# Performance work log

Hardware: AMD Instinct MI355X
Metric: run time of the kernel (lower is better)

The kernel has to match this reference:

```python
import math
import jax, jax.numpy as jnp
from jax import lax
import numpy as np

D_MODEL = 1024
BATCH = 1
SEQ = 16384
DEPTH = 4
DEC_BATCH = 8
DEC_SEQ = 2048

GRID_W = 64
HEAD_DIM = 64
A_HEADS = 4
A_KV_HEADS = 2
B_HEADS = 4
B_KV_HEADS = 2
WINDOW = 128
BAND_BLOCK = 128
C_HEADS = 4
C_NOPE = 64
C_ROPE = 32
C_V = 64
C_Q_LORA = 384
C_KV_LORA = 256
D_HEADS = 4
D_HEAD_DIM = 32
N_BRANCH = 4
BRANCH_W = 256
D_FF = 2816
Q_BLOCK = 128
ROPE_THETA = 10000.0
EPS = 1e-6
NEG_BIG = -1e30
PROJ_SIZES = (A_HEADS * HEAD_DIM, A_KV_HEADS * HEAD_DIM, A_KV_HEADS * HEAD_DIM,
              B_HEADS * HEAD_DIM, B_KV_HEADS * HEAD_DIM, B_KV_HEADS * HEAD_DIM,
              C_Q_LORA, C_KV_LORA, C_ROPE,
              2 * D_HEADS * D_HEAD_DIM, 2 * D_HEADS * D_HEAD_DIM, 2 * D_HEADS * D_HEAD_DIM,
              N_BRANCH * D_MODEL)
PROJ_COLS = sum(PROJ_SIZES)


def rms_norm(x, g):
    xf = x.astype(jnp.float32)
    y = xf * lax.rsqrt(jnp.mean(xf * xf, axis=-1, keepdims=True) + EPS)
    return (y * g.astype(jnp.float32)).astype(x.dtype)


def rope_cos_sin(pos, dim):
    inv = 1.0 / (ROPE_THETA ** (jnp.arange(0, dim, 2, dtype=jnp.float32) / dim))
    ang = pos[:, None] * inv[None, :]
    ang = jnp.concatenate([ang, ang], axis=-1)
    return jnp.cos(ang), jnp.sin(ang)


def rotate_half(x):
    x1, x2 = jnp.split(x, 2, axis=-1)
    return jnp.concatenate([-x2, x1], axis=-1)


def apply_rope(x, cos, sin):
    c = cos[:, None, :].astype(x.dtype)
    s = sin[:, None, :].astype(x.dtype)
    return x * c + rotate_half(x) * s


def axial_rope(x, row_cs, col_cs):
    half = x.shape[-1] // 2
    return jnp.concatenate([apply_rope(x[..., :half], *row_cs),
                            apply_rope(x[..., half:], *col_cs)], axis=-1)


def sweep_query_blocks(fn, q):
    b, s = q.shape[0], q.shape[1]
    nb = s // Q_BLOCK
    qb = jnp.moveaxis(q.reshape((b, nb, Q_BLOCK) + q.shape[2:]), 1, 0)
    out = jnp.moveaxis(lax.map(fn, qb), 0, 1)
    return out.reshape((b, s) + out.shape[3:])


def dense_gqa(q, k, v, scale):
    def block(qb):
        s = jnp.einsum('bqhgd,bkhd->bhgqk', qb, k).astype(jnp.float32) * scale
        p = jax.nn.softmax(s, axis=-1).astype(v.dtype)
        return jnp.einsum('bhgqk,bkhd->bqhgd', p, v)
    return sweep_query_blocks(block, q)


def banded_sink_gqa(q, k, v, sink, scale):
    b, s, hkv, g, d = q.shape
    nb = s // BAND_BLOCK
    qb = q.reshape(b, nb, BAND_BLOCK, hkv, g, d)
    pad = ((0, 0), (BAND_BLOCK, BAND_BLOCK), (0, 0), (0, 0))
    kp = jnp.pad(k, pad).reshape(b, nb + 2, BAND_BLOCK, hkv, d)
    vp = jnp.pad(v, pad).reshape(b, nb + 2, BAND_BLOCK, hkv, v.shape[-1])
    kw = jnp.concatenate([kp[:, :-2], kp[:, 1:-1], kp[:, 2:]], axis=2)
    vw = jnp.concatenate([vp[:, :-2], vp[:, 1:-1], vp[:, 2:]], axis=2)
    sc = jnp.einsum('bnqhgd,bnkhd->bnhgqk', qb, kw).astype(jnp.float32) * scale
    qpos = jnp.arange(BAND_BLOCK)[:, None]
    kpos = jnp.arange(3 * BAND_BLOCK)[None, :] - BAND_BLOCK
    in_window = jnp.abs(kpos - qpos) <= WINDOW
    abs_k = jnp.arange(nb)[:, None] * BAND_BLOCK + kpos
    in_range = (abs_k >= 0) & (abs_k < s)
    valid = in_window[None, :, :] & in_range[:, None, :]
    sc = jnp.where(valid[None, :, None, None, :, :], sc, NEG_BIG)
    sink_col = jnp.broadcast_to(sink.reshape(hkv, g)[None, None, :, :, None, None].astype(jnp.float32),
                                sc.shape[:-1] + (1,))
    p = jax.nn.softmax(jnp.concatenate([sc, sink_col], axis=-1), axis=-1)[..., :-1]
    o = jnp.einsum('bnhgqk,bnkhd->bnqhgd', p.astype(v.dtype), vw)
    return o.reshape(b, s, hkv, g, v.shape[-1])


def differential_attention(q, k, v, lam, scale):
    def block(qb):
        sc = jnp.einsum('bqhcd,bkhcd->bhcqk', qb, k).astype(jnp.float32) * scale
        p = jax.nn.softmax(sc, axis=-1)
        a = (p[:, :, 0] - lam * p[:, :, 1]).astype(v.dtype)
        return jnp.einsum('bhqk,bkhd->bqhd', a, v)
    return sweep_query_blocks(block, q)


def swiglu(x, wi, wo):
    gate, up = jnp.split(x @ wi, 2, axis=-1)
    return (jax.nn.silu(gate) * up) @ wo


def token_mixing(xn, w_in, a_qk_g, b_sink, c_q_g, c_kv_g, c_w_uq, c_w_ukv,
                 d_lam, d_sub_g, w_branch, w_out, lambda_init, ropes):
    row_cs, col_cs, rope64, rope32 = ropes
    b, s, _ = xn.shape
    proj = xn @ w_in
    offs = np.cumsum(PROJ_SIZES)[:-1].tolist()
    (aq, ak, av, bq, bk, bv, cq, ckv, ckpe, dq, dk, dv, gl) = jnp.split(proj, offs, axis=-1)

    aq = axial_rope(rms_norm(aq.reshape(b, s, A_HEADS, HEAD_DIM), a_qk_g[0]), row_cs, col_cs)
    ak = axial_rope(rms_norm(ak.reshape(b, s, A_KV_HEADS, HEAD_DIM), a_qk_g[1]), row_cs, col_cs)
    av = av.reshape(b, s, A_KV_HEADS, HEAD_DIM)
    oa = dense_gqa(aq.reshape(b, s, A_KV_HEADS, A_HEADS // A_KV_HEADS, HEAD_DIM), ak, av,
                   HEAD_DIM ** -0.5)

    bq = apply_rope(bq.reshape(b, s, B_HEADS, HEAD_DIM), *rope64)
    bk = apply_rope(bk.reshape(b, s, B_KV_HEADS, HEAD_DIM), *rope64)
    bv = bv.reshape(b, s, B_KV_HEADS, HEAD_DIM)
    ob = banded_sink_gqa(bq.reshape(b, s, B_KV_HEADS, B_HEADS // B_KV_HEADS, HEAD_DIM), bk, bv,
                         b_sink, HEAD_DIM ** -0.5)

    cqh = (rms_norm(cq, c_q_g) @ c_w_uq).reshape(b, s, C_HEADS, C_NOPE + C_ROPE)
    q_nope, q_pe = cqh[..., :C_NOPE], apply_rope(cqh[..., C_NOPE:], *rope32)
    kvh = (rms_norm(ckv, c_kv_g) @ c_w_ukv).reshape(b, s, C_HEADS, C_NOPE + C_V)
    k_nope, cv = kvh[..., :C_NOPE], kvh[..., C_NOPE:]
    k_pe = apply_rope(ckpe.reshape(b, s, 1, C_ROPE), *rope32)
    cq_full = jnp.concatenate([q_nope, q_pe], axis=-1)
    ck_full = jnp.concatenate([k_nope, jnp.broadcast_to(k_pe, (b, s, C_HEADS, C_ROPE))], axis=-1)
    oc = dense_gqa(cq_full[:, :, :, None, :], ck_full, cv, (C_NOPE + C_ROPE) ** -0.5)

    dq = apply_rope(dq.reshape(b, s, 2 * D_HEADS, D_HEAD_DIM), *rope32).reshape(b, s, D_HEADS, 2, D_HEAD_DIM)
    dk = apply_rope(dk.reshape(b, s, 2 * D_HEADS, D_HEAD_DIM), *rope32).reshape(b, s, D_HEADS, 2, D_HEAD_DIM)
    dv = dv.reshape(b, s, D_HEADS, 2 * D_HEAD_DIM)
    lf = d_lam.astype(jnp.float32)
    lam = jnp.exp(jnp.sum(lf[0] * lf[1])) - jnp.exp(jnp.sum(lf[2] * lf[3])) + lambda_init
    od = differential_attention(dq, dk, dv, lam, D_HEAD_DIM ** -0.5)
    od = rms_norm(od, d_sub_g) * (1.0 - lambda_init)

    branches = jnp.stack([oa.reshape(b, s, BRANCH_W), ob.reshape(b, s, BRANCH_W),
                          oc.reshape(b, s, BRANCH_W), od.reshape(b, s, BRANCH_W)], axis=2)
    gates = jax.nn.sigmoid(gl.reshape(b, s, N_BRANCH, D_MODEL))
    merged = jnp.sum(gates * jnp.einsum('bsnc,ncd->bsnd', branches, w_branch), axis=2)
    return merged @ w_out


def run_trunk(x, norm_g, w_in, a_qk_norm, b_sink, c_q_norm, c_kv_norm, c_w_uq, c_w_ukv,
              d_lambda, d_subln, w_branch, w_out, ffn_wi, ffn_wo):
    s = x.shape[1]
    rows = s // GRID_W
    row = jnp.repeat(jnp.arange(rows, dtype=jnp.float32), GRID_W)
    col = jnp.tile(jnp.arange(GRID_W, dtype=jnp.float32), rows)
    pos = jnp.arange(s, dtype=jnp.float32)
    ropes = (rope_cos_sin(row, HEAD_DIM // 2), rope_cos_sin(col, HEAD_DIM // 2),
             rope_cos_sin(pos, HEAD_DIM), rope_cos_sin(pos, C_ROPE))
    for l in range(DEPTH):
        g = norm_g[l]
        lambda_init = 0.8 - 0.6 * math.exp(-0.3 * l)
        x = x + 0.5 * rms_norm(swiglu(rms_norm(x, g[0]), ffn_wi[l, 0], ffn_wo[l, 0]), g[1])
        mix = token_mixing(rms_norm(x, g[2]), w_in[l], a_qk_norm[l], b_sink[l], c_q_norm[l],
                           c_kv_norm[l], c_w_uq[l], c_w_ukv[l], d_lambda[l], d_subln[l],
                           w_branch[l], w_out[l], lambda_init, ropes)
        x = x + rms_norm(mix, g[3])
        x = x + 0.5 * rms_norm(swiglu(rms_norm(x, g[4]), ffn_wi[l, 1], ffn_wo[l, 1]), g[5])
    return x


def setup_inputs(seed: int = 0) -> dict:
    key = jax.random.key(seed)
    ks = jax.random.split(key, 17)
    f32 = jnp.float32
    nrm = lambda k, shp, sc: jax.random.normal(k, shp, f32) * sc
    return {
        "x_prompt": nrm(ks[0], (BATCH, SEQ, D_MODEL), 1.0),
        "x_sample": nrm(ks[1], (DEC_BATCH, DEC_SEQ, D_MODEL), 1.0),
        "norm_g": 1.0 + nrm(ks[2], (DEPTH, 6, D_MODEL), 0.05),
        "w_in": nrm(ks[3], (DEPTH, D_MODEL, PROJ_COLS), D_MODEL ** -0.5),
        "a_qk_norm": 1.0 + nrm(ks[4], (DEPTH, 2, HEAD_DIM), 0.05),
        "b_sink": nrm(ks[5], (DEPTH, B_HEADS), 0.5),
        "c_q_norm": 1.0 + nrm(ks[6], (DEPTH, C_Q_LORA), 0.05),
        "c_kv_norm": 1.0 + nrm(ks[7], (DEPTH, C_KV_LORA), 0.05),
        "c_w_uq": nrm(ks[8], (DEPTH, C_Q_LORA, C_HEADS * (C_NOPE + C_ROPE)), C_Q_LORA ** -0.5),
        "c_w_ukv": nrm(ks[9], (DEPTH, C_KV_LORA, C_HEADS * (C_NOPE + C_V)), C_KV_LORA ** -0.5),
        "d_lambda": nrm(ks[10], (DEPTH, 4, D_HEAD_DIM), 0.1),
        "d_subln": 1.0 + nrm(ks[11], (DEPTH, 2 * D_HEAD_DIM), 0.05),
        "w_branch": nrm(ks[12], (DEPTH, N_BRANCH, BRANCH_W, D_MODEL), BRANCH_W ** -0.5),
        "w_out": nrm(ks[13], (DEPTH, D_MODEL, D_MODEL), D_MODEL ** -0.5),
        "ffn_wi": nrm(ks[14], (DEPTH, 2, D_MODEL, 2 * D_FF), D_MODEL ** -0.5),
        "ffn_wo": nrm(ks[15], (DEPTH, 2, D_FF, D_MODEL), D_FF ** -0.5),
    }


def reference(x_prompt, x_sample, norm_g, w_in, a_qk_norm, b_sink, c_q_norm, c_kv_norm,
              c_w_uq, c_w_ukv, d_lambda, d_subln, w_branch, w_out, ffn_wi, ffn_wo):
    y_prompt = run_trunk(x_prompt, norm_g, w_in, a_qk_norm, b_sink, c_q_norm, c_kv_norm,
                         c_w_uq, c_w_ukv, d_lambda, d_subln, w_branch, w_out, ffn_wi, ffn_wo)
    y_sample = run_trunk(x_sample, norm_g, w_in, a_qk_norm, b_sink, c_q_norm, c_kv_norm,
                         c_w_uq, c_w_ukv, d_lambda, d_subln, w_branch, w_out, ffn_wi, ffn_wo)
    return (y_prompt, y_sample)
```

## Files before the change

### kernel.hip

```cpp
#include <hip/hip_runtime.h>
#include <hip/hip_cooperative_groups.h>
#include <cstdio>
#include <cstdint>
namespace cg = cooperative_groups;

#ifndef MULTI_LAUNCH
#define MULTI_LAUNCH 0
#endif

#define DI __device__ __forceinline__
typedef unsigned short u16;
typedef __attribute__((ext_vector_type(8))) short bf16x8;
typedef __attribute__((ext_vector_type(16))) float f32x16;
typedef __attribute__((ext_vector_type(2))) float f32x2_t;
typedef __attribute__((ext_vector_type(2))) __bf16 bf16x2_t;

constexpr int T = 32768;
constexpr int DM = 1024;
constexpr int DFF = 2816;
constexpr int NPROJ = 6560;
constexpr int SEQ0 = 16384;
constexpr int DSEQ = 2048;
constexpr float EPS = 1e-6f;
constexpr int NTHR = 512;
constexpr int LSTR = 72;
constexpr int SMEM_BYTES = 2 * 2 * 256 * LSTR * 2;

constexpr size_t W_WI = 0;
constexpr size_t W_WO = W_WI + 2ull * 5632 * 1024;
constexpr size_t W_WIN = W_WO + 2ull * 1024 * 2816;
constexpr size_t W_WUQ = W_WIN + 6656ull * 1024;
constexpr size_t W_WUKV = W_WUQ + 512ull * 384;
constexpr size_t W_WB = W_WUKV + 512ull * 256;
constexpr size_t W_WOUT = W_WB + 1024ull * 1024;
constexpr size_t W_TOTAL = W_WOUT + 1024ull * 1024;

constexpr size_t OFF_W = 0;
constexpr size_t OFF_XN = OFF_W + W_TOTAL * 2;
constexpr size_t OFF_R2 = OFF_XN + (size_t)T * 1024 * 2;
constexpr size_t OFF_QKV = OFF_R2 + (size_t)T * 4096 * 2;
constexpr size_t OFF_SS = OFF_QKV + (size_t)T * 3456 * 2;
constexpr size_t OFF_R64 = OFF_SS + (size_t)T * 20 * 4;
constexpr size_t OFF_R32 = OFF_R64 + 16384ull * 32 * 8;
constexpr size_t WS_NEEDED = OFF_R32 + 16384ull * 16 * 8;

constexpr size_t Q_QA = 0;
constexpr size_t Q_KA = (size_t)T * 256;
constexpr size_t Q_VTA = (size_t)T * 384;
constexpr size_t Q_QB = (size_t)T * 512;
constexpr size_t Q_KB = (size_t)T * 768;
constexpr size_t Q_VTB = (size_t)T * 896;
constexpr size_t Q_CQ = (size_t)T * 1024;
constexpr size_t Q_CKV = (size_t)T * 1408;
constexpr size_t Q_QC = (size_t)T * 1664;
constexpr size_t Q_KC = (size_t)T * 2048;
constexpr size_t Q_VTC = (size_t)T * 2432;
constexpr size_t Q_QD = (size_t)T * 2688;
constexpr size_t Q_KD = (size_t)T * 2944;
constexpr size_t Q_VTD = (size_t)T * 3200;
constexpr size_t Q_MERGED = 0;
constexpr size_t Q_Y = (size_t)T * 1024;

struct Params {
  const float* x_prompt; const float* x_sample; const float* norm_g; const float* w_in;
  const float* a_qk_norm; const float* b_sink; const float* c_q_norm; const float* c_kv_norm;
  const float* c_w_uq; const float* c_w_ukv; const float* d_lambda; const float* d_subln;
  const float* w_branch; const float* w_out; const float* ffn_wi; const float* ffn_wo;
  float* out; char* ws;
  int phase_lo; int phase_hi; int coop; int pad0;
};

DI unsigned pk2(float a, float b) {
  f32x2_t v = {a, b};
  bf16x2_t r = __builtin_convertvector(v, bf16x2_t);
  return __builtin_bit_cast(unsigned, r);
}
DI u16 f2bf(float a) { return (u16)(pk2(a, 0.f) & 0xffffu); }
DI float bf2f(unsigned bits16) { return __uint_as_float(bits16 << 16); }
DI int crow(int v, int h) { return (v & 3) + 8 * (v >> 2) + 4 * h; }
DI int pos_of(int tok) { return tok < SEQ0 ? tok : ((tok - SEQ0) & (DSEQ - 1)); }
#define MFMA32(a, b, c) __builtin_amdgcn_mfma_f32_32x32x16_bf16((a), (b), (c), 0, 0, 0)

typedef __attribute__((ext_vector_type(4))) unsigned u32x4;
DI u32x4 gld16(const void* p) { u32x4 r; asm volatile("global_load_dwordx4 %0, %1, off" : "=v"(r) : "v"(p)); return r; }
DI void wait_vm0(u32x4& a) { asm volatile("s_waitcnt vmcnt(0)" : "+v"(a) :: "memory"); }
DI void wait_vm0(u32x4& a, u32x4& b) { asm volatile("s_waitcnt vmcnt(0)" : "+v"(a), "+v"(b) :: "memory"); }
DI void wait_vm0(u32x4& a, u32x4& b, u32x4& c) { asm volatile("s_waitcnt vmcnt(0)" : "+v"(a), "+v"(b), "+v"(c) :: "memory"); }
DI void wait_vm0(u32x4& a, u32x4& b, u32x4& c, u32x4& d) { asm volatile("s_waitcnt vmcnt(0)" : "+v"(a), "+v"(b), "+v"(c), "+v"(d) :: "memory"); }
DI int opaque_tid() { int t = threadIdx.x; asm volatile("" : "+v"(t)); return t; }
DI float wave_sum(float v) {
#pragma unroll
  for (int m = 32; m >= 1; m >>= 1) v += __shfl_xor(v, m);
  return v;
}

DI void rope32_blk(f32x16& a, const float2* __restrict__ tab, int h) {
#pragma unroll
  for (int v = 0; v < 8; ++v) {
    float2 cs = tab[crow(v, h)];
    float x1 = a[v], x2 = a[v + 8];
    a[v] = x1 * cs.x - x2 * cs.y;
    a[v + 8] = x2 * cs.x + x1 * cs.y;
  }
}
DI void rope64_blk(f32x16& a0, f32x16& a1, const float2* __restrict__ tab, int h) {
#pragma unroll
  for (int v = 0; v < 16; ++v) {
    float2 cs = tab[crow(v, h)];
    float x1 = a0[v], x2 = a1[v];
    a0[v] = x1 * cs.x - x2 * cs.y;
    a1[v] = x2 * cs.x + x1 * cs.y;
  }
}
DI void store_rows(u16* __restrict__ base, int ld, int col0, const f32x16& a, int tok, int h) {
#pragma unroll
  for (int vq = 0; vq < 4; ++vq) {
    uint2 pk;
    pk.x = pk2(a[4 * vq], a[4 * vq + 1]);
    pk.y = pk2(a[4 * vq + 2], a[4 * vq + 3]);
    *(uint2*)(base + (size_t)tok * ld + col0 + 8 * vq + 4 * h) = pk;
  }
}
DI void store_T(u16* __restrict__ base, int row0, const f32x16& a, int tok, int h) {
#pragma unroll
  for (int v = 0; v < 16; ++v) base[(size_t)(row0 + crow(v, h)) * T + tok] = f2bf(a[v]);
}

enum { M_FFNUP = 0, M_Y = 1, M_PROJ = 2, M_CUQ = 3, M_CUKV = 4, M_MERGE = 5, M_GATE = 6 };

template <int MODE, int NJ>
DI void gemm_epilogue(f32x16 (&acc)[2][NJ], int fbase, int tbase, int r, int h, const Params& P, int layer) {
  char* ws = P.ws;
  u16* qkv = (u16*)(ws + OFF_QKV);
  const float2* R64 = (const float2*)(ws + OFF_R64);
  const float2* R32 = (const float2*)(ws + OFF_R32);
  float* SS = (float*)(ws + OFF_SS);
  if constexpr (MODE == M_FFNUP) {
    u16* H = (u16*)(ws + OFF_R2);
    const int hf0 = (fbase >> 6) * 32;
#pragma unroll
    for (int j = 0; j < NJ; ++j) {
      const int tok = tbase + j * 32 + r;
      f32x16 o;
#pragma unroll
      for (int v = 0; v < 16; ++v) {
        float g = acc[0][j][v], u = acc[1][j][v];
        o[v] = g / (1.f + __expf(-g)) * u;
      }
      store_rows(H, DFF, hf0, o, tok, h);
    }
  } else if constexpr (MODE == M_Y) {
    float* Y = (float*)(qkv + Q_Y);
#pragma unroll
    for (int j = 0; j < NJ; ++j) {
      const int tok = tbase + j * 32 + r;
#pragma unroll
      for (int i = 0; i < 2; ++i)
#pragma unroll
        for (int vq = 0; vq < 4; ++vq) {
          float4 o = {acc[i][j][4 * vq], acc[i][j][4 * vq + 1], acc[i][j][4 * vq + 2], acc[i][j][4 * vq + 3]};
          *(float4*)(Y + (size_t)tok * DM + fbase + i * 32 + 8 * vq + 4 * h) = o;
        }
    }
  } else if constexpr (MODE == M_PROJ) {
    if (fbase < 384) {
      const bool isK = fbase >= 256;
      const float* g = P.a_qk_norm + layer * 128 + (isK ? 64 : 0);
      u16* dst = qkv + (isK ? Q_KA : Q_QA);
      const int ld = isK ? 128 : 256;
      const int c0 = isK ? fbase - 256 : fbase;
      float gv[2][16];
#pragma unroll
      for (int i = 0; i < 2; ++i)
#pragma unroll
        for (int v = 0; v < 16; ++v) gv[i][v] = g[i * 32 + crow(v, h)];
#pragma unroll
      for (int j = 0; j < NJ; ++j) {
        const int tok = tbase + j * 32 + r;
        const int pos = pos_of(tok);
        float ss = 0.f;
#pragma unroll
        for (int i = 0; i < 2; ++i)
#pragma unroll
          for (int v = 0; v < 16; ++v) ss += acc[i][j][v] * acc[i][j][v];
        ss += __shfl_xor(ss, 32);
        const float rs = rsqrtf(ss * (1.f / 64.f) + EPS);
#pragma unroll
        for (int i = 0; i < 2; ++i)
#pragma unroll
          for (int v = 0; v < 16; ++v) acc[i][j][v] *= rs * gv[i][v];
        rope32_blk(acc[0][j], R32 + (size_t)(pos >> 6) * 16, h);
        rope32_blk(acc[1][j], R32 + (size_t)(pos & 63) * 16, h);
        store_rows(dst, ld, c0, acc[0][j], tok, h);
        store_rows(dst, ld, c0 + 32, acc[1][j], tok, h);
      }
    } else if (fbase < 512) {
#pragma unroll
      for (int j = 0; j < NJ; ++j) {
        const int tok = tbase + j * 32 + r;
        store_T(qkv + Q_VTA, fbase - 384, acc[0][j], tok, h);
        store_T(qkv + Q_VTA, fbase - 384 + 32, acc[1][j], tok, h);
      }
    } else if (fbase < 896) {
      const bool isK = fbase >= 768;
      u16* dst = qkv + (isK ? Q_KB : Q_QB);
      const int ld = isK ? 128 : 256;
      const int c0 = isK ? fbase - 768 : fbase - 512;
#pragma unroll
// ... 151 lines not shown
  const u16* wp = Wt + (size_t)(f0 + crow_) * K + ccol;
  const u16* xp = X + (size_t)(t0 + crow_) * ldx + ccol;

  auto gload = [&](int kt) {
#pragma unroll
    for (int i = 0; i < 4; ++i) wreg[i] = gld16(wp + (size_t)(i * 64) * K + kt * 64);
#pragma unroll
    for (int i = 0; i < NJ; ++i) xreg[i] = gld16(xp + (size_t)(i * 64) * ldx + kt * 64);
  };
  auto sstore = [&](int buf) {
    wait_vm0(wreg[0], wreg[1], wreg[2], wreg[3]);
    if constexpr (NJ == 4) wait_vm0(xreg[0], xreg[1], xreg[2], xreg[3]);
    else wait_vm0(xreg[0], xreg[1]);
#pragma unroll
    for (int i = 0; i < 4; ++i) *(u32x4*)(sW + (buf * 256 + i * 64 + crow_) * LSTR + ccol) = wreg[i];
#pragma unroll
    for (int i = 0; i < NJ; ++i) *(u32x4*)(sX + (buf * XROWS + i * 64 + crow_) * LSTR + ccol) = xreg[i];
  };
  const int fbase = f0 + wf * 64, tbase = t0 + wt * (NJ * 32);

  gload(0);
  sstore(0);
  __syncthreads();
  for (int kt = 0; kt < nk; ++kt) {
    const int buf = kt & 1;
    if (kt + 1 < nk) gload(kt + 1);
    const u16* aW = sW + (buf * 256 + wf * 64 + r) * LSTR + h * 8;
    const u16* aX = sX + (buf * XROWS + wt * (NJ * 32) + r) * LSTR + h * 8;
#pragma unroll
    for (int ks = 0; ks < 4; ++ks) {
      bf16x8 wfrag[2], xfrag[NJ];
#pragma unroll
      for (int i = 0; i < 2; ++i) wfrag[i] = *(const bf16x8*)(aW + i * 32 * LSTR + ks * 16);
#pragma unroll
      for (int j = 0; j < NJ; ++j) xfrag[j] = *(const bf16x8*)(aX + j * 32 * LSTR + ks * 16);
#pragma unroll
      for (int i = 0; i < 2; ++i)
#pragma unroll
        for (int j = 0; j < NJ; ++j) acc[i][j] = MFMA32(wfrag[i], xfrag[j], acc[i][j]);
    }
    if constexpr (MODE == M_MERGE) {
      if ((kt & 3) == 3) {
        const int br = kt >> 2;
        const u16* G = (const u16*)(P.ws + OFF_R2);
#pragma unroll
        for (int j = 0; j < NJ; ++j) {
          const int tok = tbase + j * 32 + r;
#pragma unroll
          for (int i = 0; i < 2; ++i)
#pragma unroll
            for (int vq = 0; vq < 4; ++vq) {
              uint2 gp = *(const uint2*)(G + (size_t)tok * 4096 + br * 1024 + fbase + i * 32 + 8 * vq + 4 * h);
              tot[i][j][4 * vq + 0] += bf2f(gp.x & 0xffffu) * acc[i][j][4 * vq + 0];
              tot[i][j][4 * vq + 1] += bf2f(gp.x >> 16) * acc[i][j][4 * vq + 1];
              tot[i][j][4 * vq + 2] += bf2f(gp.y & 0xffffu) * acc[i][j][4 * vq + 2];
              tot[i][j][4 * vq + 3] += bf2f(gp.y >> 16) * acc[i][j][4 * vq + 3];
              acc[i][j][4 * vq + 0] = 0.f; acc[i][j][4 * vq + 1] = 0.f;
              acc[i][j][4 * vq + 2] = 0.f; acc[i][j][4 * vq + 3] = 0.f;
            }
        }
      }
    }
    if (kt + 1 < nk) sstore(buf ^ 1);
    __syncthreads();
  }
  if constexpr (MODE == M_MERGE) gemm_epilogue<MODE, NJ>(tot, fbase, tbase, r, h, P, layer);
  else gemm_epilogue<MODE, NJ>(acc, fbase, tbase, r, h, P, layer);
}

template <int MODE, int NJ>
DI void gemm_phase(const u16* Wt, const u16* X, int ldx, int K, int nF, char* smem, const Params& P, int layer) {
  constexpr int TT = NJ * 64;
  const int nT = T / TT;
  const int ntiles = nF * nT;
  for (int idx = blockIdx.x; idx < ntiles; idx += gridDim.x) {
    const int tt_lo = idx & 15;
    const int rest = idx >> 4;
    const int ft = rest % nF;
    const int tt = (rest / nF) * 16 + tt_lo;
    gemm_tile<MODE, NJ>(Wt, X, ldx, K, ft * 256, tt * TT, smem, P, layer);
  }
}

template <int DQK, int NCOMP, bool BAND, bool DIFF>
DI void attn_item(const u16* __restrict__ Q, int ldq, const u16* __restrict__ Kp, int ldk, const u16* __restrict__ Vt,
                  int qtok0, int kbeg, int kend, float sc_l2, float sink_l2, float lam, float onorm,
                  const float* __restrict__ subg, u16* __restrict__ O, char* smem) {
  constexpr int DC = DQK / NCOMP;
  constexpr int KS = DC / 16;
  constexpr int KSTR = DQK + 8;
  constexpr int KCH = DQK / 8;
  u16* sK = (u16*)smem;
  u16* sV = sK + 2 * 64 * KSTR;
  const int tid = opaque_tid(), lane = tid & 63, wave = tid >> 6, r = lane & 31, h = lane >> 5;
  const int qtok = qtok0 + wave * 32 + r;

  bf16x8 qf[NCOMP][KS];
#pragma unroll
  for (int c = 0; c < NCOMP; ++c)
#pragma unroll
    for (int ks = 0; ks < KS; ++ks) qf[c][ks] = *(const bf16x8*)(Q + (size_t)qtok * ldq + c * DC + ks * 16 + 8 * h);

  f32x16 Oa[NCOMP][2];
  float m[NCOMP], l[NCOMP];
#pragma unroll
  for (int c = 0; c < NCOMP; ++c) {
#pragma unroll
    for (int d = 0; d < 2; ++d)
#pragma unroll
      for (int v = 0; v < 16; ++v) Oa[c][d][v] = 0.f;
    m[c] = BAND ? sink_l2 : -1e30f;
    l[c] = (BAND && h == 0) ? 1.f : 0.f;
  }

  constexpr bool K2 = (64 * KCH > NTHR);
  const int kc0 = tid, kc1 = (tid + NTHR < 64 * KCH) ? tid + NTHR : tid;
  const int krow0 = kc0 / KCH, kcc0 = kc0 % KCH, krow1 = kc1 / KCH, kcc1 = kc1 % KCH;
  const u16* kg0 = Kp + (size_t)krow0 * ldk + kcc0 * 8;
  const u16* kg1 = Kp + (size_t)krow1 * ldk + kcc1 * 8;
  const u16* vg = Vt + (size_t)(tid >> 3) * T + (tid & 7) * 8;
  const int ks0 = krow0 * KSTR + kcc0 * 8, ks1 = krow1 * KSTR + kcc1 * 8;
  const int vs0 = (tid >> 3) * LSTR + (tid & 7) * 8;
  u32x4 kreg0, kreg1, vreg;
#define ATT_GLOAD(k0_)                                                   \
  do {                                                                   \
    kreg0 = gld16(kg0 + (size_t)(k0_) * ldk);                            \
    if constexpr (K2) kreg1 = gld16(kg1 + (size_t)(k0_) * ldk);          \
    vreg = gld16(vg + (k0_));                                            \
  } while (0)
#define ATT_SSTORE(buf_)                                                 \
  do {                                                                   \
    if constexpr (K2) wait_vm0(kreg0, kreg1, vreg); else wait_vm0(kreg0, vreg); \
    *(u32x4*)(sK + (buf_) * 64 * KSTR + ks0) = kreg0;                    \
    if constexpr (K2) *(u32x4*)(sK + (buf_) * 64 * KSTR + ks1) = kreg1;  \
    *(u32x4*)(sV + (buf_) * 64 * LSTR + vs0) = vreg;                     \
  } while (0)

  const int ntl = (kend - kbeg) >> 6;
  ATT_GLOAD(kbeg);
  ATT_SSTORE(0);
  __syncthreads();
  for (int t = 0; t < ntl; ++t) {
    const int buf = t & 1;
    const int k0 = kbeg + t * 64;
    if (t + 1 < ntl) ATT_GLOAD(k0 + 64);
    bf16x8 pf[NCOMP][2][2];
#pragma unroll
    for (int c = 0; c < NCOMP; ++c) {
      f32x16 S[2];
#pragma unroll
      for (int kb = 0; kb < 2; ++kb) {
#pragma unroll
        for (int v = 0; v < 16; ++v) S[kb][v] = 0.f;
#pragma unroll
        for (int ks = 0; ks < KS; ++ks) {
          bf16x8 kf = *(const bf16x8*)(sK + (buf * 64 + kb * 32 + r) * KSTR + c * DC + ks * 16 + 8 * h);
          S[kb] = MFMA32(kf, qf[c][ks], S[kb]);
        }
      }
      float mx = -1e30f;
#pragma unroll
      for (int kb = 0; kb < 2; ++kb)
#pragma unroll
        for (int v = 0; v < 16; ++v) {
          float tv = S[kb][v] * sc_l2;
          if (BAND) {
            const int kp = k0 + kb * 32 + crow(v, h);
            const int d = kp - qtok;
            if (d > 128 || d < -128) tv = -1e30f;
          }
          S[kb][v] = tv;
          mx = fmaxf(mx, tv);
        }
      mx = fmaxf(mx, __shfl_xor(mx, 32));
      const float mnew = fmaxf(m[c], mx);
      const float alpha = __builtin_amdgcn_exp2f(m[c] - mnew);
      m[c] = mnew;
      float rsum = 0.f;
#pragma unroll
      for (int kb = 0; kb < 2; ++kb)
#pragma unroll
        for (int v = 0; v < 16; ++v) {
          float p = __builtin_amdgcn_exp2f(S[kb][v] - mnew);
          S[kb][v] = p;
          rsum += p;
        }
      l[c] = l[c] * alpha + rsum;
#pragma unroll
      for (int d = 0; d < 2; ++d)
#pragma unroll
        for (int v = 0; v < 16; ++v) Oa[c][d][v] *= alpha;
#pragma unroll
      for (int kb = 0; kb < 2; ++kb)
#pragma unroll
        for (int s = 0; s < 2; ++s) {
          uint4 pk;
          pk.x = pk2(S[kb][8 * s + 0], S[kb][8 * s + 1]);
          pk.y = pk2(S[kb][8 * s + 2], S[kb][8 * s + 3]);
          pk.z = pk2(S[kb][8 * s + 4], S[kb][8 * s + 5]);
          pk.w = pk2(S[kb][8 * s + 6], S[kb][8 * s + 7]);
          pf[c][kb][s] = __builtin_bit_cast(bf16x8, pk);
        }
    }
#pragma unroll
    for (int d = 0; d < 2; ++d)
#pragma unroll
      for (int kb = 0; kb < 2; ++kb)
#pragma unroll
        for (int s = 0; s < 2; ++s) {
          const u16* vp = sV + (buf * 64 + d * 32 + r) * LSTR + kb * 32 + 16 * s + 4 * h;
          uint2 lo = *(const uint2*)(vp);
          uint2 hi = *(const uint2*)(vp + 8);
          uint4 vv = {lo.x, lo.y, hi.x, hi.y};
          bf16x8 vf = __builtin_bit_cast(bf16x8, vv);
#pragma unroll
          for (int c = 0; c < NCOMP; ++c) Oa[c][d] = MFMA32(vf, pf[c][kb][s], Oa[c][d]);
        }
    if (t + 1 < ntl) ATT_SSTORE(buf ^ 1);
    __syncthreads();
  }

  float inv[NCOMP];
#pragma unroll
  for (int c = 0; c < NCOMP; ++c) {
    float lt = l[c] + __shfl_xor(l[c], 32);
    inv[c] = 1.f / lt;
  }
  if constexpr (DIFF) {
    float ss = 0.f;
#pragma unroll
    for (int d = 0; d < 2; ++d)
#pragma unroll
      for (int v = 0; v < 16; ++v) {
        float o = Oa[0][d][v] * inv[0] - lam * Oa[1][d][v] * inv[1];
        Oa[0][d][v] = o;
        ss += o * o;
      }
    ss += __shfl_xor(ss, 32);
    const float rs = rsqrtf(ss * (1.f / 64.f) + EPS) * onorm;
#pragma unroll
    for (int d = 0; d < 2; ++d)
#pragma unroll
      for (int v = 0; v < 16; ++v) Oa[0][d][v] *= rs * subg[d * 32 + crow(v, h)];
  } else {
#pragma unroll
    for (int d = 0; d < 2; ++d)
#pragma unroll
      for (int v = 0; v < 16; ++v) Oa[0][d][v] *= inv[0];
  }
  store_rows(O, 1024, 0, Oa[0][0], qtok, h);
  store_rows(O, 1024, 32, Oa[0][1], qtok, h);
}

DI void attn_phase(const Params& P, int layer, char* smem) {
  char* ws = P.ws;
  u16* qkv = (u16*)(ws + OFF_QKV);
  u16* BR = (u16*)(ws + OFF_XN);
  const float L2E = 1.4426950408889634f;
  const float lambda_init = 0.8f - 0.6f * __expf(-0.3f * (float)layer);
  float lam;
  {
    const float* dl = P.d_lambda + layer * 128;
    float s1 = 0.f, s2 = 0.f;
    for (int i = 0; i < 32; ++i) { s1 += dl[i] * dl[32 + i]; s2 += dl[64 + i] * dl[96 + i]; }
    lam = __expf(s1) - __expf(s2) + lambda_init;
  }
  for (int it = blockIdx.x; it < 2048; it += gridDim.x) {
    const int cls = it >> 8;
    if (cls < 6) {
      const int idx = it & 255;
      const int head = (idx & 7) >> 1;
      const int qb = ((idx >> 3) << 1) + (idx & 1);
      int qtok0, kbeg, kend;
      if (cls < 3) { qtok0 = qb * 256; kbeg = 0; kend = SEQ0; }
      else { const int s = qb >> 3; kbeg = SEQ0 + s * DSEQ; kend = kbeg + DSEQ; qtok0 = kbeg + (qb & 7) * 256; }
      const int typ = cls % 3;
      if (typ == 0) {
        attn_item<64, 2, false, true>(qkv + Q_QD + head * 64, 256, qkv + Q_KD + head * 64, 256,
                                      qkv + Q_VTD + (size_t)head * 64 * T, qtok0, kbeg, kend,
                                      0.17677669529663687f * L2E, 0.f, lam, 1.f - lambda_init,
                                      P.d_subln + layer * 64, BR + 768 + head * 64, smem);
      } else if (typ == 1) {
        attn_item<96, 1, false, false>(qkv + Q_QC + head * 96, 384, qkv + Q_KC + head * 96, 384,
                                       qkv + Q_VTC + (size_t)head * 64 * T, qtok0, kbeg, kend,
                                       0.10206207261596577f * L2E, 0.f, 0.f, 1.f, nullptr, BR + 512 + head * 64, smem);
      } else {
        attn_item<64, 1, false, false>(qkv + Q_QA + head * 64, 256, qkv + Q_KA + (head >> 1) * 64, 128,
                                       qkv + Q_VTA + (size_t)(head >> 1) * 64 * T, qtok0, kbeg, kend,
                                       0.125f * L2E, 0.f, 0.f, 1.f, nullptr, BR + head * 64, smem);
      }
    } else {
      const int idx = it - 1536;
      const int head = (idx & 7) >> 1;
      const int qbg = ((idx >> 3) << 1) + (idx & 1);
      const int qtok0 = qbg * 256;
      int sb, se;
      if (qtok0 < SEQ0) { sb = 0; se = SEQ0; }
      else { sb = SEQ0 + ((qtok0 - SEQ0) / DSEQ) * DSEQ; se = sb + DSEQ; }
      const int kbeg = max(sb, qtok0 - 128), kend = min(se, qtok0 + 256 + 128);
      const float sink = P.b_sink[layer * 4 + head];
      attn_item<64, 1, true, false>(qkv + Q_QB + head * 64, 256, qkv + Q_KB + (head >> 1) * 64, 128,
                                    qkv + Q_VTB + (size_t)(head >> 1) * 64 * T, qtok0, kbeg, kend,
                                    0.125f * L2E, sink * L2E, 0.f, 1.f, nullptr, BR + 256 + head * 64, smem);
    }
  }
}

DI void ew_phase(const Params& P, const float* __restrict__ Y, float coef, const float* __restrict__ gpost,
                 const float* __restrict__ gnext, bool from_inputs) {
  const int tid = opaque_tid();
  const int lane = tid & 63, wave = tid >> 6;
  u16* XN = (u16*)(P.ws + OFF_XN);
  for (int tok = blockIdx.x * 8 + wave; tok < T; tok += gridDim.x * 8) {
    const float* xs = from_inputs ? (tok < SEQ0 ? P.x_prompt + (size_t)tok * DM : P.x_sample + (size_t)(tok - SEQ0) * DM)
                                  : P.out + (size_t)tok * DM;
    float4 x[4];
#pragma unroll
    for (int i = 0; i < 4; ++i) x[i] = *(const float4*)(xs + (i * 64 + lane) * 4);
    if (Y) {
      float4 y[4];
      float ss = 0.f;
#pragma unroll
      for (int i = 0; i < 4; ++i) {
        y[i] = *(const float4*)(Y + (size_t)tok * DM + (i * 64 + lane) * 4);
        ss += y[i].x * y[i].x + y[i].y * y[i].y + y[i].z * y[i].z + y[i].w * y[i].w;
      }
      ss = wave_sum(ss);
      const float rs = rsqrtf(ss * (1.f / 1024.f) + EPS) * coef;
#pragma unroll
      for (int i = 0; i < 4; ++i) {
        float4 g = *(const float4*)(gpost + (i * 64 + lane) * 4);
        x[i].x += y[i].x * rs * g.x; x[i].y += y[i].y * rs * g.y;
        x[i].z += y[i].z * rs * g.z; x[i].w += y[i].w * rs * g.w;
      }
    }
#pragma unroll
    for (int i = 0; i < 4; ++i) *(float4*)(P.out + (size_t)tok * DM + (i * 64 + lane) * 4) = x[i];
    if (gnext) {
      float ss = 0.f;
#pragma unroll
      for (int i = 0; i < 4; ++i) ss += x[i].x * x[i].x + x[i].y * x[i].y + x[i].z * x[i].z + x[i].w * x[i].w;
      ss = wave_sum(ss);
      const float rs = rsqrtf(ss * (1.f / 1024.f) + EPS);
#pragma unroll
      for (int i = 0; i < 4; ++i) {
        float4 g = *(const float4*)(gnext + (i * 64 + lane) * 4);
        uint2 pk;
        pk.x = pk2(x[i].x * rs * g.x, x[i].y * rs * g.y);
        pk.y = pk2(x[i].z * rs * g.z, x[i].w * rs * g.w);
        *(uint2*)(XN + (size_t)tok * DM + (i * 64 + lane) * 4) = pk;
      }
    }
  }
}

DI int colmap(int mode, int n, int nsrc) {
  if (mode == 1) { return ((n >> 5) & 1) * DFF + (n >> 6) * 32 + (n & 31); }
  if (mode == 2) {
    if (n < 1664) return n;
    if (n < 2432) return n + 32;
    if (n < 2464) return n - 2432 + 1664;
    if (n < 2560) return -1;
    return n - 96;
  }
  return n < nsrc ? n : -1;
}
DI void conv_job(u16* __restrict__ dst, const float* __restrict__ src, int Nd, int K, int lds, int mode,
                 const float* __restrict__ kscale) {
  const int total = Nd * (K >> 3);
  const int gthreads = gridDim.x * NTHR;
  for (int idx = blockIdx.x * NTHR + opaque_tid(); idx < total; idx += gthreads) {
    const int n = idx % Nd, k8 = idx / Nd;
    const int col = colmap(mode, n, lds);
    float v[8];
#pragma unroll
    for (int j = 0; j < 8; ++j) {
      float x = 0.f;
      if (col >= 0) {
        x = src[(size_t)(k8 * 8 + j) * lds + col];
        if (kscale) x *= kscale[k8 * 8 + j];
      }
      v[j] = x;
    }
    uint4 pk = {pk2(v[0], v[1]), pk2(v[2], v[3]), pk2(v[4], v[5]), pk2(v[6], v[7])};
    *(uint4*)(dst + (size_t)n * K + k8 * 8) = pk;
  }
// ... 123 lines not shown
```

Measured before the change: 19.61 ms.

## Software-pipeline attention with triple-buffered 128-key tiles and split differential attention

Restructures the attention inner loop so two 64-key halves are interleaved. The QK MFMA for one half overlaps the softmax of the other, and K/V loads go through a 3-slot shared-memory ring. Other changes: rescaling of the output accumulator is skipped when the row max does not grow, and V is stored in a permuted token order (store_T bit swap) so fragments load as one 16-byte read. Differential attention is split into two sequential single-map passes that hand off through a new fp32 workspace buffer. This adds workspace traffic, larger shared-memory and register use, and correctness risk from the permuted layout and the minimum tile-count assumptions.

```diff
diff --git a/kernel.hip b/kernel.hip
--- a/kernel.hip
+++ b/kernel.hip
@@ -2,6 +2,7 @@
 #include <hip/hip_cooperative_groups.h>
 #include <cstdio>
 #include <cstdint>
+#include <type_traits>
 namespace cg = cooperative_groups;
 
 #ifndef MULTI_LAUNCH
@@ -42,7 +43,8 @@
 constexpr size_t OFF_SS = OFF_QKV + (size_t)T * 3456 * 2;
 constexpr size_t OFF_R64 = OFF_SS + (size_t)T * 20 * 4;
 constexpr size_t OFF_R32 = OFF_R64 + 16384ull * 32 * 8;
-constexpr size_t WS_NEEDED = OFF_R32 + 16384ull * 16 * 8;
+constexpr size_t OFF_DS = OFF_R32 + 16384ull * 16 * 8;
+constexpr size_t WS_NEEDED = OFF_DS + (size_t)T * 256 * 4;
 
 constexpr size_t Q_QA = 0;
 constexpr size_t Q_KA = (size_t)T * 256;
@@ -122,8 +124,9 @@
   }
 }
 DI void store_T(u16* __restrict__ base, int row0, const f32x16& a, int tok, int h) {
-#pragma unroll
-  for (int v = 0; v < 16; ++v) base[(size_t)(row0 + crow(v, h)) * T + tok] = f2bf(a[v]);
+  const int tp = (tok & ~12) | ((tok & 4) << 1) | ((tok & 8) >> 1);
+#pragma unroll
+  for (int v = 0; v < 16; ++v) base[(size_t)(row0 + crow(v, h)) * T + tp] = f2bf(a[v]);
 }
 
 enum { M_FFNUP = 0, M_Y = 1, M_PROJ = 2, M_CUQ = 3, M_CUKV = 4, M_MERGE = 5, M_GATE = 6 };
@@ -441,16 +444,19 @@
   }
 }
 
-template <int DQK, int NCOMP, bool BAND, bool DIFF>
+template <int DQK, int NCOMP, bool BAND, int EPI>
 DI void attn_item(const u16* __restrict__ Q, int ldq, const u16* __restrict__ Kp, int ldk, const u16* __restrict__ Vt,
                   int qtok0, int kbeg, int kend, float sc_l2, float sink_l2, float lam, float onorm,
-                  const float* __restrict__ subg, u16* __restrict__ O, char* smem) {
+                  const float* __restrict__ subg, u16* __restrict__ O, float* __restrict__ DS, char* smem) {
   constexpr int DC = DQK / NCOMP;
   constexpr int KS = DC / 16;
-  constexpr int KSTR = DQK + 8;
-  constexpr int KCH = DQK / 8;
+  constexpr int KEYS = (NCOMP == 1) ? 128 : 64;
+  constexpr int KSTR = DQK + 8, VSTR = KEYS + 8;
+  constexpr int KCH = DQK / 8, VCH = KEYS / 8;
+  constexpr int NKC = KEYS * KCH / NTHR, NVC = 64 * VCH / NTHR;
+  constexpr int KSLOT = KEYS * KSTR, VSLOT = 64 * VSTR;
   u16* sK = (u16*)smem;
-  u16* sV = sK + 2 * 64 * KSTR;
+  u16* sV = sK + 3 * KSLOT;
   const int tid = opaque_tid(), lane = tid & 63, wave = tid >> 6, r = lane & 31, h = lane >> 5;
   const int qtok = qtok0 + wave * 32 + r;
 
@@ -472,112 +478,181 @@
     l[c] = (BAND && h == 0) ? 1.f : 0.f;
   }
 
-  constexpr bool K2 = (64 * KCH > NTHR);
-  const int kc0 = tid, kc1 = (tid + NTHR < 64 * KCH) ? tid + NTHR : tid;
-  const int krow0 = kc0 / KCH, kcc0 = kc0 % KCH, krow1 = kc1 / KCH, kcc1 = kc1 % KCH;
-  const u16* kg0 = Kp + (size_t)krow0 * ldk + kcc0 * 8;
-  const u16* kg1 = Kp + (size_t)krow1 * ldk + kcc1 * 8;
-  const u16* vg = Vt + (size_t)(tid >> 3) * T + (tid & 7) * 8;
-  const int ks0 = krow0 * KSTR + kcc0 * 8, ks1 = krow1 * KSTR + kcc1 * 8;
-  const int vs0 = (tid >> 3) * LSTR + (tid & 7) * 8;
-  u32x4 kreg0, kreg1, vreg;
-#define ATT_GLOAD(k0_)                                                   \
-  do {                                                                   \
-    kreg0 = gld16(kg0 + (size_t)(k0_) * ldk);                            \
-    if constexpr (K2) kreg1 = gld16(kg1 + (size_t)(k0_) * ldk);          \
-    vreg = gld16(vg + (k0_));                                            \
-  } while (0)
-#define ATT_SSTORE(buf_)                                                 \
-  do {                                                                   \
-    if constexpr (K2) wait_vm0(kreg0, kreg1, vreg); else wait_vm0(kreg0, vreg); \
-    *(u32x4*)(sK + (buf_) * 64 * KSTR + ks0) = kreg0;                    \
-    if constexpr (K2) *(u32x4*)(sK + (buf_) * 64 * KSTR + ks1) = kreg1;  \
-    *(u32x4*)(sV + (buf_) * 64 * LSTR + vs0) = vreg;                     \
-  } while (0)
-
-  const int ntl = (kend - kbeg) >> 6;
-  ATT_GLOAD(kbeg);
-  ATT_SSTORE(0);
+  const u16* kg[NKC]; int kso[NKC];
+#pragma unroll
+  for (int i = 0; i < NKC; ++i) {
+    const int c = tid + i * NTHR;
+    const int row = c / KCH, cc = c % KCH;
+    kg[i] = Kp + (size_t)(kbeg + row) * ldk + cc * 8;
+    kso[i] = row * KSTR + cc * 8;
+  }
+  const u16* vg[NVC]; int vso[NVC];
+#pragma unroll
+  for (int i = 0; i < NVC; ++i) {
+    const int c = tid + i * NTHR;
+    const int row = c / VCH, cc = c % VCH;
+    vg[i] = Vt + (size_t)row * T + kbeg + cc * 8;
+    vso[i] = row * VSTR + cc * 8;
+  }
+  u32x4 kreg[NKC], vreg[NVC];
+  auto loadK = [&](int t) {
+#pragma unroll
+    for (int i = 0; i < NKC; ++i) kreg[i] = gld16(kg[i] + (size_t)t * KEYS * ldk);
+  };
+  auto loadV = [&](int t) {
+#pragma unroll
+    for (int i = 0; i < NVC; ++i) vreg[i] = gld16(vg[i] + t * KEYS);
+  };
+  auto waitK = [&]() {
+    if constexpr (NKC == 1) wait_vm0(kreg[0]);
+    else if constexpr (NKC == 2) wait_vm0(kreg[0], kreg[1]);
+    else wait_vm0(kreg[0], kreg[1], kreg[2]);
+  };
+  auto waitV = [&]() {
+    if constexpr (NVC == 1) wait_vm0(vreg[0]);
+    else wait_vm0(vreg[0], vreg[1]);
+  };
+  auto storeK = [&](int slot) {
+#pragma unroll
+    for (int i = 0; i < NKC; ++i) *(u32x4*)(sK + slot * KSLOT + kso[i]) = kreg[i];
+  };
+  auto storeV = [&](int slot) {
+#pragma unroll
+    for (int i = 0; i < NVC; ++i) *(u32x4*)(sV + slot * VSLOT + vso[i]) = vreg[i];
+  };
+
+  f32x16 S0[2], S1[2];
+  bf16x8 pfA[2][2], pfB[2][2];
+  float alpha_pend = 1.f;
+  bool need_pend = false;
+
+  auto att_S = [&](auto uu_t, f32x16 (&S)[2], int slot) {
+    constexpr int UU = decltype(uu_t)::value;
+    constexpr int C = (NCOMP == 2) ? UU : 0;
+    const u16* base = sK + slot * KSLOT + ((NCOMP == 1 ? UU * 64 : 0) + r) * KSTR + (NCOMP == 2 ? UU * DC : 0) + 8 * h;
+#pragma unroll
+    for (int kb = 0; kb < 2; ++kb) {
+#pragma unroll
+      for (int v = 0; v < 16; ++v) S[kb][v] = 0.f;
+#pragma unroll
+      for (int ks = 0; ks < KS; ++ks) {
+        bf16x8 kf = *(const bf16x8*)(base + kb * 32 * KSTR + ks * 16);
+        S[kb] = MFMA32(kf, qf[C][ks], S[kb]);
+      }
+    }
+  };
+  auto att_PV = [&](auto uu_t, const bf16x8 (&pf)[2][2], int slot) {
+    constexpr int UU = decltype(uu_t)::value;
+    constexpr int C = (NCOMP == 2) ? UU : 0;
+    const u16* base = sV + slot * VSLOT + r * VSTR + (NCOMP == 1 ? UU * 64 : 0) + 8 * h;
+#pragma unroll
+    for (int d = 0; d < 2; ++d)
+#pragma unroll
+      for (int kb = 0; kb < 2; ++kb)
+#pragma unroll
+        for (int s = 0; s < 2; ++s) {
+          bf16x8 vf = *(const bf16x8*)(base + d * 32 * VSTR + kb * 32 + 16 * s);
+          Oa[C][d] = MFMA32(vf, pf[kb][s], Oa[C][d]);
+        }
+  };
+  auto att_rescale = [&](auto uu_t) {
+    constexpr int UU = decltype(uu_t)::value;
+    constexpr int C = (NCOMP == 2) ? UU : 0;
+    if (need_pend) {
+#pragma unroll
+      for (int d = 0; d < 2; ++d)
+#pragma unroll
+        for (int v = 0; v < 16; ++v) Oa[C][d][v] *= alpha_pend;
+    }
+  };
+  auto att_softmax = [&](auto uu_t, f32x16 (&S)[2], bf16x8 (&pf)[2][2], int kpos0) {
+    constexpr int UU = decltype(uu_t)::value;
+    constexpr int C = (NCOMP == 2) ? UU : 0;
+    if constexpr (BAND) {
+#pragma unroll
+      for (int kb = 0; kb < 2; ++kb)
+#pragma unroll
+        for (int v = 0; v < 16; ++v) {
+          const int d = kpos0 + kb * 32 + crow(v, h) - qtok;
+          if (d > 128 || d < -128) S[kb][v] = -1e30f;
+        }
+    }
+    float mx = S[0][0];
+#pragma unroll
+    for (int kb = 0; kb < 2; ++kb)
+#pragma unroll
+      for (int v = 0; v < 16; ++v) mx = fmaxf(mx, S[kb][v]);
+    mx = fmaxf(mx, __shfl_xor(mx, 32));
+    const float mold = m[C];
+    const float mnew = fmaxf(mold, mx * sc_l2);
+    need_pend = __builtin_amdgcn_ballot_w64(mnew > mold) != 0;
+    alpha_pend = __builtin_amdgcn_exp2f(mold - mnew);
+    m[C] = mnew;
+    float rsum = 0.f;
+#pragma unroll
+    for (int kb = 0; kb < 2; ++kb)
+#pragma unroll
+      for (int v = 0; v < 16; ++v) {
+        float p = __builtin_amdgcn_exp2f(__builtin_fmaf(S[kb][v], sc_l2, -mnew));
+        S[kb][v] = p;
+        rsum += p;
+      }
+    l[C] = l[C] * alpha_pend + rsum;
+#pragma unroll
+    for (int kb = 0; kb < 2; ++kb)
+#pragma unroll
+      for (int s = 0; s < 2; ++s) {
+        u32x4 pk;
+        pk.x = pk2(S[kb][8 * s + 0], S[kb][8 * s + 1]);
+        pk.y = pk2(S[kb][8 * s + 2], S[kb][8 * s + 3]);
+        pk.z = pk2(S[kb][8 * s + 4], S[kb][8 * s + 5]);
+        pk.w = pk2(S[kb][8 * s + 6], S[kb][8 * s + 7]);
+        pf[kb][s] = __builtin_bit_cast(bf16x8, pk);
+      }
+  };
+  using U0 = std::integral_constant<int, 0>;
+  using U1 = std::integral_constant<int, 1>;
+
+  const int ntl = (kend - kbeg) / KEYS;
+  auto step = [&](auto first_t, auto lk_t, auto lv_t, int t, int sa, int sb, int sc) {
+    constexpr bool FIRST = decltype(first_t)::value, LK = decltype(lk_t)::value, LV = decltype(lv_t)::value;
+    if constexpr (LK) loadK(t + 2);
+    if constexpr (LV) loadV(t + 1);
+    if constexpr (!FIRST) att_rescale(U1{});
+    att_S(U1{}, S1, sa);
+    if constexpr (!FIRST) att_PV(U1{}, pfB, sc);
+    att_softmax(U0{}, S0, pfA, kbeg + t * KEYS);
+    att_rescale(U0{});
+    if constexpr (LV) att_S(U0{}, S0, sb);
+    att_PV(U0{}, pfA, sa);
+    att_softmax(U1{}, S1, pfB, kbeg + t * KEYS + 64);
+    if constexpr (LK) { waitK(); storeK(sc); }
+    if constexpr (LV) { waitV(); storeV(sb); }
+    __syncthreads();
+  };
+  using TT = std::true_type;
+  using FF = std::false_type;
+
+  loadK(0); loadV(0);
+  waitK(); waitV();
+  storeK(0); storeV(0);
+  loadK(1);
+  waitK();
+  storeK(1);
   __syncthreads();
-  for (int t = 0; t < ntl; ++t) {
-    const int buf = t & 1;
-    const int k0 = kbeg + t * 64;
-    if (t + 1 < ntl) ATT_GLOAD(k0 + 64);
-    bf16x8 pf[NCOMP][2][2];
-#pragma unroll
-    for (int c = 0; c < NCOMP; ++c) {
-      f32x16 S[2];
-#pragma unroll
-      for (int kb = 0; kb < 2; ++kb) {
-#pragma unroll
-        for (int v = 0; v < 16; ++v) S[kb][v] = 0.f;
-#pragma unroll
-        for (int ks = 0; ks < KS; ++ks) {
-          bf16x8 kf = *(const bf16x8*)(sK + (buf * 64 + kb * 32 + r) * KSTR + c * DC + ks * 16 + 8 * h);
-          S[kb] = MFMA32(kf, qf[c][ks], S[kb]);
-        }
-      }
-      float mx = -1e30f;
-#pragma unroll
-      for (int kb = 0; kb < 2; ++kb)
-#pragma unroll
-        for (int v = 0; v < 16; ++v) {
-          float tv = S[kb][v] * sc_l2;
-          if (BAND) {
-            const int kp = k0 + kb * 32 + crow(v, h);
-            const int d = kp - qtok;
-            if (d > 128 || d < -128) tv = -1e30f;
-          }
-          S[kb][v] = tv;
-          mx = fmaxf(mx, tv);
-        }
-      mx = fmaxf(mx, __shfl_xor(mx, 32));
-      const float mnew = fmaxf(m[c], mx);
-      const float alpha = __builtin_amdgcn_exp2f(m[c] - mnew);
-      m[c] = mnew;
-      float rsum = 0.f;
-#pragma unroll
-      for (int kb = 0; kb < 2; ++kb)
-#pragma unroll
-        for (int v = 0; v < 16; ++v) {
-          float p = __builtin_amdgcn_exp2f(S[kb][v] - mnew);
-          S[kb][v] = p;
-          rsum += p;
-        }
-      l[c] = l[c] * alpha + rsum;
-#pragma unroll
-      for (int d = 0; d < 2; ++d)
-#pragma unroll
-        for (int v = 0; v < 16; ++v) Oa[c][d][v] *= alpha;
-#pragma unroll
-      for (int kb = 0; kb < 2; ++kb)
-#pragma unroll
-        for (int s = 0; s < 2; ++s) {
-          uint4 pk;
-          pk.x = pk2(S[kb][8 * s + 0], S[kb][8 * s + 1]);
-          pk.y = pk2(S[kb][8 * s + 2], S[kb][8 * s + 3]);
-          pk.z = pk2(S[kb][8 * s + 4], S[kb][8 * s + 5]);
-          pk.w = pk2(S[kb][8 * s + 6], S[kb][8 * s + 7]);
-          pf[c][kb][s] = __builtin_bit_cast(bf16x8, pk);
-        }
-    }
-#pragma unroll
-    for (int d = 0; d < 2; ++d)
-#pragma unroll
-      for (int kb = 0; kb < 2; ++kb)
-#pragma unroll
-        for (int s = 0; s < 2; ++s) {
-          const u16* vp = sV + (buf * 64 + d * 32 + r) * LSTR + kb * 32 + 16 * s + 4 * h;
-          uint2 lo = *(const uint2*)(vp);
-          uint2 hi = *(const uint2*)(vp + 8);
-          uint4 vv = {lo.x, lo.y, hi.x, hi.y};
-          bf16x8 vf = __builtin_bit_cast(bf16x8, vv);
-#pragma unroll
-          for (int c = 0; c < NCOMP; ++c) Oa[c][d] = MFMA32(vf, pf[c][kb][s], Oa[c][d]);
-        }
-    if (t + 1 < ntl) ATT_SSTORE(buf ^ 1);
-    __syncthreads();
-  }
+  att_S(U0{}, S0, 0);
+  int sa = 0, sb = 1, sc = 2;
+  step(TT{}, TT{}, TT{}, 0, sa, sb, sc);
+  { int tmp = sa; sa = sb; sb = sc; sc = tmp; }
+  for (int t = 1; t < ntl - 2; ++t) {
+    step(FF{}, TT{}, TT{}, t, sa, sb, sc);
+    int tmp = sa; sa = sb; sb = sc; sc = tmp;
+  }
+  step(FF{}, FF{}, TT{}, ntl - 2, sa, sb, sc);
+  { int tmp = sa; sa = sb; sb = sc; sc = tmp; }
+  step(FF{}, FF{}, FF{}, ntl - 1, sa, sb, sc);
+  att_rescale(U1{});
+  att_PV(U1{}, pfB, sa);
 
   float inv[NCOMP];
 #pragma unroll
@@ -585,30 +660,45 @@
     float lt = l[c] + __shfl_xor(l[c], 32);
     inv[c] = 1.f / lt;
   }
-  if constexpr (DIFF) {
-    float ss = 0.f;
+  if constexpr (EPI == 1) {
 #pragma unroll
     for (int d = 0; d < 2; ++d)
 #pragma unroll
-      for (int v = 0; v < 16; ++v) {
-        float o = Oa[0][d][v] * inv[0] - lam * Oa[1][d][v] * inv[1];
-        Oa[0][d][v] = o;
-        ss += o * o;
-      }
-    ss += __shfl_xor(ss, 32);
-    const float rs = rsqrtf(ss * (1.f / 64.f) + EPS) * onorm;
-#pragma unroll
-    for (int d = 0; d < 2; ++d)
-#pragma unroll
-      for (int v = 0; v < 16; ++v) Oa[0][d][v] *= rs * subg[d * 32 + crow(v, h)];
+      for (int vq = 0; vq < 4; ++vq) {
+        float4 o = {Oa[0][d][4 * vq] * inv[0], Oa[0][d][4 * vq + 1] * inv[0], Oa[0][d][4 * vq + 2] * inv[0], Oa[0][d][4 * vq + 3] * inv[0]};
+        *(float4*)(DS + (size_t)qtok * 256 + d * 32 + 8 * vq + 4 * h) = o;
+      }
   } else {
-#pragma unroll
-    for (int d = 0; d < 2; ++d)
-#pragma unroll
-      for (int v = 0; v < 16; ++v) Oa[0][d][v] *= inv[0];
-  }
-  store_rows(O, 1024, 0, Oa[0][0], qtok, h);
-  store_rows(O, 1024, 32, Oa[0][1], qtok, h);
+    if constexpr (EPI == 2) {
+      float ss = 0.f;
+#pragma unroll
+      for (int d = 0; d < 2; ++d)
+#pragma unroll
+        for (int vq = 0; vq < 4; ++vq) {
+          const float4 o1 = *(const float4*)(DS + (size_t)qtok * 256 + d * 32 + 8 * vq + 4 * h);
+          const float a0 = o1.x - lam * Oa[0][d][4 * vq] * inv[0];
+          const float a1 = o1.y - lam * Oa[0][d][4 * vq + 1] * inv[0];
+          const float a2 = o1.z - lam * Oa[0][d][4 * vq + 2] * inv[0];
+          const float a3 = o1.w - lam * Oa[0][d][4 * vq + 3] * inv[0];
+          Oa[0][d][4 * vq] = a0; Oa[0][d][4 * vq + 1] = a1; Oa[0][d][4 * vq + 2] = a2; Oa[0][d][4 * vq + 3] = a3;
+          ss += a0 * a0 + a1 * a1 + a2 * a2 + a3 * a3;
+        }
+      ss += __shfl_xor(ss, 32);
+      const float rs = rsqrtf(ss * (1.f / 64.f) + EPS) * onorm;
+#pragma unroll
+      for (int d = 0; d < 2; ++d)
+#pragma unroll
+        for (int v = 0; v < 16; ++v) Oa[0][d][v] *= rs * subg[d * 32 + crow(v, h)];
+    } else {
+#pragma unroll
+      for (int d = 0; d < 2; ++d)
+#pragma unroll
+        for (int v = 0; v < 16; ++v) Oa[0][d][v] *= inv[0];
+    }
+    store_rows(O, 1024, 0, Oa[0][0], qtok, h);
+    store_rows(O, 1024, 32, Oa[0][1], qtok, h);
+  }
+  __syncthreads();
 }
 
 DI void attn_phase(const Params& P, int layer, char* smem) {
@@ -635,18 +725,23 @@
       else { const int s = qb >> 3; kbeg = SEQ0 + s * DSEQ; kend = kbeg + DSEQ; qtok0 = kbeg + (qb & 7) * 256; }
       const int typ = cls % 3;
       if (typ == 0) {
-        attn_item<64, 2, false, true>(qkv + Q_QD + head * 64, 256, qkv + Q_KD + head * 64, 256,
-                                      qkv + Q_VTD + (size_t)head * 64 * T, qtok0, kbeg, kend,
-                                      0.17677669529663687f * L2E, 0.f, lam, 1.f - lambda_init,
-                                      P.d_subln + layer * 64, BR + 768 + head * 64, smem);
+        float* DS = (float*)(ws + OFF_DS) + head * 64;
+        attn_item<32, 1, false, 1>(qkv + Q_QD + head * 64, 256, qkv + Q_KD + head * 64, 256,
+                                   qkv + Q_VTD + (size_t)head * 64 * T, qtok0, kbeg, kend,
+                                   0.17677669529663687f * L2E, 0.f, lam, 1.f - lambda_init,
+                                   P.d_subln + layer * 64, BR + 768 + head * 64, DS, smem);
+        attn_item<32, 1, false, 2>(qkv + Q_QD + head * 64 + 32, 256, qkv + Q_KD + head * 64 + 32, 256,
+                                   qkv + Q_VTD + (size_t)head * 64 * T, qtok0, kbeg, kend,
+                                   0.17677669529663687f * L2E, 0.f, lam, 1.f - lambda_init,
+                                   P.d_subln + layer * 64, BR + 768 + head * 64, DS, smem);
       } else if (typ == 1) {
-        attn_item<96, 1, false, false>(qkv + Q_QC + head * 96, 384, qkv + Q_KC + head * 96, 384,
+        attn_item<96, 1, false, 0>(qkv + Q_QC + head * 96, 384, qkv + Q_KC + head * 96, 384,
                                        qkv + Q_VTC + (size_t)head * 64 * T, qtok0, kbeg, kend,
-                                       0.10206207261596577f * L2E, 0.f, 0.f, 1.f, nullptr, BR + 512 + head * 64, smem);
+                                       0.10206207261596577f * L2E, 0.f, 0.f, 1.f, nullptr, BR + 512 + head * 64, nullptr, smem);
       } else {
-        attn_item<64, 1, false, false>(qkv + Q_QA + head * 64, 256, qkv + Q_KA + (head >> 1) * 64, 128,
+        attn_item<64, 1, false, 0>(qkv + Q_QA + head * 64, 256, qkv + Q_KA + (head >> 1) * 64, 128,
                                        qkv + Q_VTA + (size_t)(head >> 1) * 64 * T, qtok0, kbeg, kend,
-                                       0.125f * L2E, 0.f, 0.f, 1.f, nullptr, BR + head * 64, smem);
+                                       0.125f * L2E, 0.f, 0.f, 1.f, nullptr, BR + head * 64, nullptr, smem);
       }
     } else {
       const int idx = it - 1536;
@@ -658,9 +753,9 @@
       else { sb = SEQ0 + ((qtok0 - SEQ0) / DSEQ) * DSEQ; se = sb + DSEQ; }
       const int kbeg = max(sb, qtok0 - 128), kend = min(se, qtok0 + 256 + 128);
       const float sink = P.b_sink[layer * 4 + head];
-      attn_item<64, 1, true, false>(qkv + Q_QB + head * 64, 256, qkv + Q_KB + (head >> 1) * 64, 128,
+      attn_item<64, 1, true, 0>(qkv + Q_QB + head * 64, 256, qkv + Q_KB + (head >> 1) * 64, 128,
                                     qkv + Q_VTB + (size_t)(head >> 1) * 64 * T, qtok0, kbeg, kend,
-                                    0.125f * L2E, sink * L2E, 0.f, 1.f, nullptr, BR + 256 + head * 64, smem);
+                                    0.125f * L2E, sink * L2E, 0.f, 1.f, nullptr, BR + 256 + head * 64, nullptr, smem);
     }
   }
 }
```

After: 18.60 ms. 1.05x faster.
